# Kernel optimization log

Hardware: AMD Instinct MI355X
Metric: run time of the kernel (lower is better)

The kernel has to match this reference:

```python
import math
import jax, jax.numpy as jnp
from jax import lax

D_MODEL = 2048
BATCH = 1
SEQ = 8192
DEPTH = 4
DEC_BATCH = 8
DEC_SEQ = 2048

N_EVEN = (DEPTH + 1) // 2
N_ODD = DEPTH // 2
EPS = 1e-6
D_FF = 5632
POOL_WIDTH = D_MODEL // 2
POOL_WINDOWS = (2, 4, 8, 16)
N_POOL_GROUPS = len(POOL_WINDOWS)
POOL_GROUP = POOL_WIDTH // N_POOL_GROUPS
HYENA_WIDTH = D_MODEL - POOL_WIDTH
HYENA_EMB_BANDS = 16
HYENA_EMB_DIM = 1 + 2 * HYENA_EMB_BANDS
HYENA_FILTER_ORDER = 64
HYENA_FAST_DECAY = 0.3
HYENA_SLOW_DECAY = 1.5
HYENA_TARGET = 1e-2
AB_IN = POOL_WIDTH + 3 * HYENA_WIDTH
N_HEADS = 16
N_KV_HEADS = 4
HEAD_DIM = 128
GQA_GROUP = N_HEADS // N_KV_HEADS
WINDOW = 128
BLOCK = 128
QKV_OUT = (N_HEADS + 2 * N_KV_HEADS) * HEAD_DIM
N_BUCKETS = 32
MAX_DISTANCE = 128


def rmsnorm(x, g):
    xf = x.astype(jnp.float32)
    y = xf * lax.rsqrt(jnp.mean(xf * xf, axis=-1, keepdims=True) + EPS)
    return (y * g.astype(jnp.float32)).astype(x.dtype)


def swiglu(h, w_in, w_out):
    gate, up = jnp.split(h @ w_in, 2, axis=-1)
    return (jax.nn.silu(gate) * up) @ w_out


def multiscale_pool(u, w_grp, scale):
    B, L, _ = u.shape
    uf = u.astype(jnp.float32)
    cs = jnp.concatenate([jnp.zeros((B, 1, POOL_WIDTH), jnp.float32), jnp.cumsum(uf, axis=1)], axis=1)
    t = jnp.arange(L)
    outs = []
    for g, w in enumerate(POOL_WINDOWS):
        sl = slice(g * POOL_GROUP, (g + 1) * POOL_GROUP)
        lo = jnp.clip(t - w // 2, 0, L)
        hi = jnp.clip(t + w // 2, 0, L)
        csg = cs[..., sl]
        s = jnp.take(csg, hi, axis=1) - jnp.take(csg, lo, axis=1)
        mean = s / (hi - lo).astype(jnp.float32)[None, :, None]
        outs.append(mean - uf[..., sl])
    p = jnp.stack(outs, axis=2).astype(u.dtype)
    y = jnp.einsum('blgc,gcd->blgd', p, w_grp).reshape(B, L, POOL_WIDTH)
    return y * scale


def hyena_filters(L, w1, b1, w2, b2, w3, b3, w4, b4, freq):
    f32 = jnp.float32
    t = jnp.linspace(0.0, 1.0, L, dtype=f32)[:, None]
    w = 2.0 * math.pi * jnp.arange(L, dtype=f32)[:, None] / L
    f = jnp.linspace(1e-4, HYENA_EMB_BANDS - 1, HYENA_EMB_BANDS, dtype=f32)[None, :]
    z = jnp.concatenate([t, jnp.cos(f * w), -jnp.sin(f * w)], axis=-1)
    fr = freq.astype(f32)
    h = jnp.sin(fr * (z @ w1.astype(f32) + b1.astype(f32)))
    h = jnp.sin(fr * (h @ w2.astype(f32) + b2.astype(f32)))
    h = jnp.sin(fr * (h @ w3.astype(f32) + b3.astype(f32)))
    h = h @ w4.astype(f32) + b4.astype(f32)
    min_decay = math.log(HYENA_TARGET) / HYENA_SLOW_DECAY
    max_decay = math.log(HYENA_TARGET) / HYENA_FAST_DECAY
    deltas = jnp.linspace(min_decay, max_decay, HYENA_WIDTH, dtype=f32)
    decay = jnp.exp(-t * jnp.abs(deltas)[None, :])
    h_f = h[:, :HYENA_WIDTH] * decay
    h_b = h[:, HYENA_WIDTH:] * decay
    k = jnp.concatenate([h_f, jnp.zeros((1, HYENA_WIDTH), f32), h_b[:0:-1]], axis=0)
    return k / jnp.sum(jnp.abs(k), axis=0, keepdims=True)


def hyena(u, conv_w, conv_b, w1, b1, w2, b2, w3, b3, w4, b4, freq, d_bias):
    B, L, _ = u.shape
    up = jnp.pad(u, ((0, 0), (1, 1), (0, 0)))
    uc = up[:, :-2] * conv_w[0] + up[:, 1:-1] * conv_w[1] + up[:, 2:] * conv_w[2] + conv_b
    x0, x1, v = jnp.split(uc, 3, axis=-1)
    k = hyena_filters(L, w1, b1, w2, b2, w3, b3, w4, b4, freq)
    v = (v * x1).astype(jnp.float32)
    vf = jnp.fft.rfft(v, n=2 * L, axis=1)
    kf = jnp.fft.rfft(k, axis=0)
    y = jnp.fft.irfft(vf * kf[None], n=2 * L, axis=1)[:, :L] + v * d_bias.astype(jnp.float32)
    return (y * x0.astype(jnp.float32)).astype(u.dtype)


def t5_buckets(rel):
    nb = N_BUCKETS // 2
    max_exact = nb // 2
    ret = (rel > 0).astype(jnp.int32) * nb
    n = jnp.abs(rel)
    large = max_exact + (jnp.log(jnp.maximum(n, 1).astype(jnp.float32) / max_exact)
                         / math.log(MAX_DISTANCE / max_exact) * (nb - max_exact)).astype(jnp.int32)
    large = jnp.minimum(large, nb - 1)
    return ret + jnp.where(n < max_exact, n, large)


def windowed_gqa(h, w_qkv, w_o, sink, rel_bias):
    B, L, _ = h.shape
    nb = L // BLOCK
    q, k, v = jnp.split(h @ w_qkv, [N_HEADS * HEAD_DIM, (N_HEADS + N_KV_HEADS) * HEAD_DIM], axis=-1)
    q = q.reshape(B, nb, BLOCK, N_KV_HEADS, GQA_GROUP, HEAD_DIM)

    def band(t):
        t = t.reshape(B, L, N_KV_HEADS, HEAD_DIM)
        t = jnp.pad(t, ((0, 0), (BLOCK, BLOCK), (0, 0), (0, 0))).reshape(B, nb + 2, BLOCK, N_KV_HEADS, HEAD_DIM)
        return jnp.concatenate([t[:, :-2], t[:, 1:-1], t[:, 2:]], axis=2)

    kb, vb = band(k), band(v)
    s = jnp.einsum('bnqkgd,bnpkd->bnkgqp', q, kb).astype(jnp.float32) / math.sqrt(HEAD_DIM)
    qi = jnp.arange(BLOCK)[:, None]
    pj = jnp.arange(3 * BLOCK)[None, :] - BLOCK
    rel = pj - qi
    bias = rel_bias.astype(jnp.float32)[t5_buckets(rel)]
    bias = bias.transpose(2, 0, 1).reshape(N_KV_HEADS, GQA_GROUP, BLOCK, 3 * BLOCK)
    kpos = jnp.arange(nb)[:, None] * BLOCK + pj
    valid = (jnp.abs(rel) <= WINDOW)[None] & ((kpos >= 0) & (kpos < L))[:, None, :]
    s = jnp.where(valid[None, :, None, None], s + bias, -jnp.inf)
    sink_l = sink.astype(jnp.float32).reshape(1, 1, N_KV_HEADS, GQA_GROUP, 1, 1)
    m = jnp.maximum(jnp.max(s, axis=-1, keepdims=True), sink_l)
    p = jnp.exp(s - m)
    p = p / (jnp.sum(p, axis=-1, keepdims=True) + jnp.exp(sink_l - m))
    o = jnp.einsum('bnkgqp,bnpkd->bnqkgd', p.astype(h.dtype), vb).reshape(B, L, N_HEADS * HEAD_DIM)
    return o @ w_o


def trunk(x, p):
    for layer in range(DEPTH):
        x = x + 0.5 * swiglu(rmsnorm(x, p['norm_ffn1'][layer]), p['ffn1_wi'][layer], p['ffn1_wo'][layer])
        h = rmsnorm(x, p['norm_mix'][layer])
        i = layer // 2
        if layer % 2 == 0:
            u = h @ p['ab_w_in'][i]
            ua, ub = u[..., :POOL_WIDTH], u[..., POOL_WIDTH:]
            ya = multiscale_pool(ua, p['pool_w'][i], p['pool_scale'][i])
            yb = hyena(ub, p['hy_conv_w'][i], p['hy_conv_b'][i],
                       p['hy_ff_w1'][i], p['hy_ff_b1'][i], p['hy_ff_w2'][i], p['hy_ff_b2'][i],
                       p['hy_ff_w3'][i], p['hy_ff_b3'][i], p['hy_ff_w4'][i], p['hy_ff_b4'][i],
                       p['hy_freq'][i], p['hy_d'][i])
            x = x + jnp.concatenate([ya, yb], axis=-1) @ p['ab_w_out'][i]
        else:
            x = x + windowed_gqa(h, p['attn_w_qkv'][i], p['attn_w_o'][i], p['attn_sink'][i], p['rel_bias'])
        x = x + 0.5 * swiglu(rmsnorm(x, p['norm_ffn2'][layer]), p['ffn2_wi'][layer], p['ffn2_wo'][layer])
    return rmsnorm(x, p['norm_final'])


def setup_inputs(seed: int = 0) -> dict:
    key = jax.random.key(seed)
    ks = jax.random.split(key, 32)
    f32 = jnp.float32

    def nrm(k, shape, scale):
        return jax.random.normal(k, shape, f32) * scale

    def gain(k, shape):
        return 1.0 + 0.05 * jax.random.normal(k, shape, f32)

    return {
        'x_prompt': nrm(ks[0], (BATCH, SEQ, D_MODEL), 1.0),
        'x_sample': nrm(ks[1], (DEC_BATCH, DEC_SEQ, D_MODEL), 1.0),
        'norm_ffn1': gain(ks[2], (DEPTH, D_MODEL)),
        'ffn1_wi': nrm(ks[3], (DEPTH, D_MODEL, 2 * D_FF), D_MODEL ** -0.5),
        'ffn1_wo': nrm(ks[4], (DEPTH, D_FF, D_MODEL), D_FF ** -0.5),
        'norm_mix': gain(ks[5], (DEPTH, D_MODEL)),
        'ab_w_in': nrm(ks[6], (N_EVEN, D_MODEL, AB_IN), D_MODEL ** -0.5),
        'pool_w': nrm(ks[7], (N_EVEN, N_POOL_GROUPS, POOL_GROUP, POOL_GROUP), POOL_GROUP ** -0.5),
        'pool_scale': 1.0 + 0.1 * jax.random.normal(ks[8], (N_EVEN, POOL_WIDTH), f32),
        'hy_conv_w': nrm(ks[9], (N_EVEN, 3, 3 * HYENA_WIDTH), 3 ** -0.5),
        'hy_conv_b': nrm(ks[10], (N_EVEN, 3 * HYENA_WIDTH), 0.02),
        'hy_ff_w1': nrm(ks[11], (N_EVEN, HYENA_EMB_DIM, HYENA_FILTER_ORDER), HYENA_EMB_DIM ** -0.5),
        'hy_ff_b1': nrm(ks[12], (N_EVEN, HYENA_FILTER_ORDER), 0.1),
        'hy_ff_w2': nrm(ks[13], (N_EVEN, HYENA_FILTER_ORDER, HYENA_FILTER_ORDER), HYENA_FILTER_ORDER ** -0.5),
        'hy_ff_b2': nrm(ks[14], (N_EVEN, HYENA_FILTER_ORDER), 0.1),
        'hy_ff_w3': nrm(ks[15], (N_EVEN, HYENA_FILTER_ORDER, HYENA_FILTER_ORDER), HYENA_FILTER_ORDER ** -0.5),
        'hy_ff_b3': nrm(ks[16], (N_EVEN, HYENA_FILTER_ORDER), 0.1),
        'hy_ff_w4': nrm(ks[17], (N_EVEN, HYENA_FILTER_ORDER, 2 * HYENA_WIDTH), HYENA_FILTER_ORDER ** -0.5),
        'hy_ff_b4': nrm(ks[18], (N_EVEN, 2 * HYENA_WIDTH), 0.1),
        'hy_freq': 1.0 + 0.1 * jax.random.normal(ks[19], (N_EVEN, HYENA_FILTER_ORDER), f32),
        'hy_d': nrm(ks[20], (N_EVEN, HYENA_WIDTH), 1.0),
        'ab_w_out': nrm(ks[21], (N_EVEN, D_MODEL, D_MODEL), D_MODEL ** -0.5),
        'attn_w_qkv': nrm(ks[22], (N_ODD, D_MODEL, QKV_OUT), D_MODEL ** -0.5),
        'attn_w_o': nrm(ks[23], (N_ODD, N_HEADS * HEAD_DIM, D_MODEL), (N_HEADS * HEAD_DIM) ** -0.5),
# ... rest of the reference not shown
```

## Files before the change

### kernel.hip

```cpp
#include <hip/hip_runtime.h>
#include <cstdio>
#include <cstdint>

#ifndef MK_PER_PHASE
#define MK_PER_PHASE 0
#endif

#define LAS __attribute__((address_space(3)))
#define GAS __attribute__((address_space(1)))
typedef unsigned short bf16;
typedef short bf16x8 __attribute__((ext_vector_type(8)));
typedef float f32x4 __attribute__((ext_vector_type(4)));
typedef float f32x2 __attribute__((ext_vector_type(2)));
typedef unsigned u32x4 __attribute__((ext_vector_type(4)));
typedef unsigned u32x2 __attribute__((ext_vector_type(2)));
typedef float f32x16 __attribute__((ext_vector_type(16)));

constexpr int D = 2048, DFF = 5632, T = 24576, TP = 8192, LS = 2048, NSEQ_S = 8;
constexpr int NH = 16, NKV = 4, HD = 128, QKV = 3072, ABIN = 4096, PW = 1024, HW = 1024;
constexpr float EPS = 1e-6f;
constexpr int NPHASES = 32;

constexpr size_t SZ_WI = (size_t)2 * DFF * D * 2, SZ_WO = (size_t)D * DFF * 2;
constexpr size_t SZ_FFN = SZ_WI + SZ_WO;
// ... 76 lines not shown
    __syncthreads();
    if (threadIdx.x == 0) {
        unsigned* bar = b.bar;
        __builtin_amdgcn_s_waitcnt(0);
        unsigned nloc = b.st[0], nx = b.st[1];
        if (nloc == 0u) { xcd_barrier_complete(bar, b.x, nloc, nx); b.st[0] = nloc; b.st[1] = nx; }
        const unsigned old = xb_add(&bar[XB_XSUB(b.x)], 1u);
        const unsigned gen = old / nloc;
        if (old + 1u == (gen + 1u) * nloc) {
            __builtin_amdgcn_fence(__ATOMIC_RELEASE, "agent");
            asm volatile("s_waitcnt vmcnt(0)" ::: "memory");
            const unsigned og = xb_add(&bar[XB_TOP], 1u);
            const unsigned tg = og / nx;
            if (og + 1u == (tg + 1u) * nx) xb_add(&bar[XB_TOPGEN], 1u);
            else XB_SPIN(xb_ld(&bar[XB_TOPGEN]) == tg, bar);
            __builtin_amdgcn_fence(__ATOMIC_ACQUIRE, "agent");
            xb_add(&bar[XB_XGEN(b.x)], 1u);
            asm volatile("s_waitcnt vmcnt(0)" ::: "memory");
        } else {
            XB_SPIN(xb_ld(&bar[XB_XGEN(b.x)]) == gen, bar);
            __builtin_amdgcn_fence(__ATOMIC_ACQUIRE, "agent");
            asm volatile("s_waitcnt vmcnt(0)" ::: "memory");
        }
    }
    __syncthreads();
}

namespace pg8 {
constexpr int BM = 256, BK = 64, HALF = 128, HTB = HALF * BK * 2, STAGE_BYTES = 8 * HTB, NXCD = 8, WGM = 8;
__host__ __device__ __forceinline__ int lds_byte(int r, int c) { const int st = (r >> 4) * 2 + (c >> 5), rr = r & 15, cc = c & 31, ob = rr * 64 + cc * 2; return st * 1024 + (ob ^ (((ob >> 9) & 1) << 5)); }
__host__ __device__ __forceinline__ void stage_rc(int b, int& R, int& C) { const int st = b / 1024, sb = b % 1024, swz = sb ^ (((sb >> 9) & 1) << 5); R = (st >> 1) * 16 + swz / 64; C = (st & 1) * 32 + (swz % 64) / 2; }
__host__ __device__ __forceinline__ int perm32(int rho) { const int n = rho >> 4, i = rho & 15; return 8 * (i >> 2) + 4 * n + (i & 3); }
struct Unit { int pm, pn; };
struct Gemm { const bf16* A; const bf16* Bt; int M, N, K, lda, ldb, acs; int ktA = 0; };
struct StaticOrder {
    int nM, nN, nwg, G, c, wgm, rev;
    __device__ void init(int M, int N, int G_, int c_, int rev_ = 0) { nM = M / BM; nN = N / BM; nwg = nM * nN; G = G_; c = c_; wgm = (nN == 8) ? 4 : WGM; rev = rev_; }
    __device__ bool next(int i, Unit& u) const {
        const long L = (long)i * G + c; if (L >= nwg) return false;
        int wgid = (int)L; { const int q = nwg / NXCD, r = nwg % NXCD, xcd = wgid % NXCD, off = wgid / NXCD; wgid = (xcd < r ? xcd * (q + 1) : r * (q + 1) + (xcd - r) * q) + off; }
        const int nig = wgm * nN, gid = wgid / nig, fm = gid * wgm, gsz = (nM - fm) < wgm ? (nM - fm) : wgm;
        u.pm = fm + ((wgid % nig) % gsz); u.pn = (wgid % nig) / gsz; if (rev) u.pm = nM - 1 - u.pm; return true;
    }
};
template <class Epi, bool ALIGN_EPI>
__device__ __forceinline__ void gemm_phase(LAS unsigned char* lds, const Gemm g, const StaticOrder& S, const Epi& E, const int tid) {
    const int wid = __builtin_amdgcn_readfirstlane(tid >> 6), lane = tid & 63, wr = wid >> 2, wc = wid & 3, fr = lane & 15, fq = lane >> 4;
    const int K = g.K, nt = K / BK;
    unsigned voffA[2], voffB[2];
#pragma unroll
    for (int i = 0; i < 2; ++i) { int R, C; stage_rc(tid * 16 + i * 8192, R, C); const int Rb = (R & ~31) + perm32(R & 31);
        voffA[i] = (unsigned)(R * g.lda + C) * 2u; voffB[i] = (unsigned)(Rb * g.ldb + C) * 2u; }
    const size_t kstep = (size_t)(BK * 2), kstepA = g.ktA ? (size_t)g.ktA : kstep;
    const size_t hstepA = (size_t)HALF * g.lda * 2, hstepB = (size_t)HALF * g.ldb * 2;
    const size_t tstepA = g.ktA ? (size_t)g.ktA * (size_t)nt : 2 * hstepA, tstepB = 2 * hstepB;
    const unsigned ldsw = (unsigned)wid * 1024u;
    const int aoff = lds_byte(wr * 64 + fr, fq * 8), boff = lds_byte(wc * 32 + fr, fq * 8);
#define PG8_SA(b, h) (((b) * 2 + (h)) * HTB)
#define PG8_SB(b, h) ((4 + (b) * 2 + (h)) * HTB)
#define PG8_STAGE(bufoff, gbase, voff) do { _Pragma("unroll") for (int _i = 0; _i < 2; ++_i) \
        __builtin_amdgcn_global_load_lds((const unsigned*)((const char*)(gbase) + (voff)[_i]), (LAS unsigned*)(lds + (bufoff) + ldsw + _i * 8192), 16, 0, 0); } while (0)
#define PG8_LDA(dst, b, h) do { _Pragma("unroll") for (int m = 0; m < 4; ++m) _Pragma("unroll") for (int k = 0; k < 2; ++k) dst[m][k] = *(const LAS bf16x8*)(lds + PG8_SA(b, h) + aoff + m * 2048 + k * 1024); } while (0)
#define PG8_LDB(dst, b, h) do { _Pragma("unroll") for (int n = 0; n < 2; ++n) _Pragma("unroll") for (int k = 0; k < 2; ++k) dst[n][k] = *(const LAS bf16x8*)(lds + PG8_SB(b, h) + boff + n * 2048 + k * 1024); } while (0)
#define PG8_MMA(ai, bj, At, Bt) do { __builtin_amdgcn_s_setprio(1); _Pragma("unroll") for (int m = 0; m < 4; ++m) _Pragma("unroll") for (int n = 0; n < 2; ++n) _Pragma("unroll") for (int k = 0; k < 2; ++k) \
        acc[ai][bj][m][n] = __builtin_amdgcn_mfma_f32_16x16x32_bf16(Bt[n][k], At[m][k], acc[ai][bj][m][n], 0, 0, 0); __builtin_amdgcn_s_setprio(0); } while (0)
#define PG8_WAIT_V(n) asm volatile("s_waitcnt vmcnt(" #n ")" ::: "memory")
#define PG8_WAIT_L(n) asm volatile("s_waitcnt lgkmcnt(" #n ")" ::: "memory")
#define PG8_BAR __builtin_amdgcn_s_barrier()
#define PG8_SCHED __builtin_amdgcn_sched_barrier(0)
    Unit cur, nxt; int ui = 0; int rs_pm = -1;
    if (!S.next(0, cur)) return;
    f32x4 acc[2][2][4][2];
#pragma unroll
    for (int a = 0; a < 2; ++a)
#pragma unroll
        for (int b = 0; b < 2; ++b)
#pragma unroll
            for (int m = 0; m < 4; ++m)
#pragma unroll
                for (int n = 0; n < 2; ++n) acc[a][b][m][n] = (f32x4){0.f, 0.f, 0.f, 0.f};
    bf16x8 At[4][2], B0[2][2], B1[2][2];
    const char* cA = (const char*)g.A + (size_t)cur.pm * tstepA + (size_t)cur.pn * g.acs; const char* cB = (const char*)g.Bt + (size_t)cur.pn * tstepB;
    PG8_STAGE(PG8_SB(0, 0), cB, voffB); PG8_STAGE(PG8_SB(0, 1), cB + hstepB, voffB); PG8_STAGE(PG8_SA(0, 0), cA, voffA); PG8_STAGE(PG8_SA(0, 1), cA + hstepA, voffA);
    if (wr == 1) PG8_BAR;
    PG8_WAIT_V(2); PG8_BAR;
    PG8_STAGE(PG8_SB(1, 0), cB + kstep, voffB); PG8_STAGE(PG8_SA(1, 0), cA + kstepA, voffA); PG8_STAGE(PG8_SB(1, 1), cB + hstepB + kstep, voffB);
    PG8_WAIT_V(6); PG8_BAR;
    for (;;) {
        const bool has_next = S.next(ui + 1, nxt);
        const char* nA = has_next ? (const char*)g.A + (size_t)nxt.pm * tstepA + (size_t)nxt.pn * g.acs : cA; const char* nB = has_next ? (const char*)g.Bt + (size_t)nxt.pn * tstepB : cB;
        for (int t = 0; t < nt; t += 2) {
            const bool last = (t == nt - 2);
            const char* a1 = cA + (size_t)(t + 1) * kstepA;
            const char* a2 = last ? nA : cA + (size_t)(t + 2) * kstepA; const char* b2 = last ? nB : cB + (size_t)(t + 2) * kstep;
            const char* a3 = a2 + kstepA; const char* b3 = b2 + kstep;
            PG8_LDB(B0, 0, 0); PG8_LDB(B1, 0, 1); PG8_SCHED; PG8_LDA(At, 0, 0); PG8_STAGE(PG8_SA(1, 1), a1 + hstepA, voffA);
            PG8_WAIT_V(8); PG8_WAIT_L(0); PG8_BAR; PG8_MMA(0, 0, At, B0); PG8_MMA(0, 1, At, B1); PG8_BAR; PG8_SCHED;
            PG8_LDA(At, 0, 1); PG8_STAGE(PG8_SB(0, 0), b2, voffB); PG8_STAGE(PG8_SB(0, 1), b2 + hstepB, voffB); PG8_STAGE(PG8_SA(0, 0), a2, voffA);
            PG8_WAIT_V(8); PG8_WAIT_L(0); PG8_BAR; PG8_MMA(1, 0, At, B0); PG8_MMA(1, 1, At, B1); PG8_BAR; PG8_SCHED;
            PG8_LDB(B0, 1, 0); PG8_LDB(B1, 1, 1); PG8_SCHED; PG8_LDA(At, 1, 0); PG8_STAGE(PG8_SA(0, 1), a2 + hstepA, voffA);
            PG8_WAIT_V(8); PG8_WAIT_L(0); PG8_BAR; PG8_MMA(0, 0, At, B0); PG8_MMA(0, 1, At, B1); PG8_BAR; PG8_SCHED;
            PG8_LDA(At, 1, 1); PG8_STAGE(PG8_SB(1, 0), b3, voffB); PG8_STAGE(PG8_SB(1, 1), b3 + hstepB, voffB); PG8_STAGE(PG8_SA(1, 0), a3, voffA);
            PG8_WAIT_V(8); PG8_WAIT_L(0); PG8_BAR; PG8_MMA(1, 0, At, B0); PG8_MMA(1, 1, At, B1); PG8_BAR; PG8_SCHED;
        }
        if constexpr (ALIGN_EPI) { if (wr == 0) PG8_BAR; }
        E(acc, cur, wr, wc, lds, rs_pm);
        if (!has_next) break;
        cur = nxt; cA = nA; cB = nB; ++ui;
        if constexpr (ALIGN_EPI) { if (wr == 1) PG8_BAR; }
    }
    PG8_WAIT_V(0);
    if constexpr (!ALIGN_EPI) { if (wr == 0) PG8_BAR; }
    PG8_BAR;
#undef PG8_SA
#undef PG8_SB
#undef PG8_STAGE
#undef PG8_LDA
#undef PG8_LDB
#undef PG8_MMA
#undef PG8_WAIT_V
#undef PG8_WAIT_L
#undef PG8_BAR
#undef PG8_SCHED
}

__device__ __forceinline__ u32x4 zero_frag() { unsigned z_ = 0u; asm volatile("" : "+v"(z_)); return (u32x4){z_, z_, z_, z_}; }
__device__ __forceinline__ void zero_acc(f32x4& a, u32x4& zb) { asm volatile("" : "+v"(zb));
    a = __builtin_amdgcn_mfma_f32_16x16x32_bf16(__builtin_bit_cast(bf16x8, zb), __builtin_bit_cast(bf16x8, zb), (f32x4){0.f, 0.f, 0.f, 0.f}, 0, 0, 0); }
// ... 218 lines not shown
            asm volatile("s_waitcnt lgkmcnt(0)" ::: "memory"); }
        bf16x8 pa0, pa1, pa2, pa3;
#define ATT_PK4(P, BASE, OUT) do { unsigned a0 = cvt_pk_bf16(P[BASE + 0], P[BASE + 1]), a1 = cvt_pk_bf16(P[BASE + 2], P[BASE + 3]);   \
        unsigned b0 = cvt_pk_bf16(P[BASE + 4], P[BASE + 5]), b1 = cvt_pk_bf16(P[BASE + 6], P[BASE + 7]);                              \
        auto r0 = __builtin_amdgcn_permlane32_swap(a0, b0, false, false); auto r1 = __builtin_amdgcn_permlane32_swap(a1, b1, false, false); \
        u32x4 w = {r0[0], r1[0], r0[1], r1[1]}; OUT = __builtin_bit_cast(bf16x8, w); } while (0)
        ATT_PK4(p0, 0, pa0); ATT_PK4(p0, 8, pa1); ATT_PK4(p1, 0, pa2); ATT_PK4(p1, 8, pa3);
#undef ATT_PK4
        { const int vb = vb0 + b * SHM_V;
          pv_one<0>(o[0], vb, pa0, pa1, pa2, pa3); pv_one<1>(o[1], vb, pa0, pa1, pa2, pa3); pv_one<2>(o[2], vb, pa0, pa1, pa2, pa3); pv_one<3>(o[3], vb, pa0, pa1, pa2, pa3); }
        }
        if (j < jlast) { asm volatile("s_waitcnt vmcnt(0)" ::: "memory"); ATT_SWRITE(b ^ 1); }
        __syncthreads();
    }
    l_reg += __builtin_amdgcn_exp2f(sink2 - m_reg);
    if (hi == 0) wsc[r32] = l_reg; asm volatile("s_waitcnt lgkmcnt(0)" ::: "memory");
    bf16* Ow = AMIXb + (size_t)(q0 + qa * 32) * D + head * 128 + r32;
#pragma unroll
    for (int r = 0; r < 16; ++r) { const int orow = crow(r, hi); const float rl = __builtin_amdgcn_rcpf(wsc[orow]);
#pragma unroll
        for (int d0 = 0; d0 < 4; ++d0) Ow[(size_t)orow * D + d0 * 32] = (bf16)f2bf(o[d0][r] * rl); }
    asm volatile("s_waitcnt lgkmcnt(0)" ::: "memory");
#undef ATT_TKEY
#undef ATT_SLOAD
#undef ATT_SWRITE
}
}

struct Args { const float* in[30]; float* out; unsigned char* ws; int ph_lo, ph_hi; };
typedef const Args __attribute__((address_space(4)))* KArgs;
enum { I_XP = 0, I_XS, I_NF1, I_F1WI, I_F1WO, I_NMIX, I_ABIN, I_POOLW, I_POOLS, I_HCW, I_HCB, I_HW1, I_HB1, I_HW2, I_HB2, I_HW3, I_HB3, I_HW4, I_HB4, I_HFREQ, I_HD,
       I_ABOUT, I_WQKV, I_WO, I_SINK, I_RELB, I_NF2, I_F2WI, I_F2WO, I_NFIN };

struct Mat { const float* src; const float* gain; bf16* dst; int K, N, srcN, swi; };
constexpr int NMAT = 34;
__device__ __forceinline__ Mat get_mat(KArgs a, int mi) {
    Mat m; m.gain = nullptr; m.swi = 0;
    unsigned char* ws = a->ws;
    if (mi < 16) { const int l = mi >> 2, w = mi & 3; unsigned char* fb = ws + WS_W + (size_t)(l * 2 + (w >> 1)) * SZ_FFN;
        if ((w & 1) == 0) { m.src = a->in[(w >> 1) ? I_F2WI : I_F1WI] + (size_t)l * D * 2 * DFF; m.gain = a->in[(w >> 1) ? I_NF2 : I_NF1] + l * D; m.dst = (bf16*)fb; m.K = D; m.N = 2 * DFF; m.srcN = 2 * DFF; m.swi = 1; }
        else { m.src = a->in[(w >> 1) ? I_F2WO : I_F1WO] + (size_t)l * DFF * D; m.dst = (bf16*)(fb + SZ_WI); m.K = DFF; m.N = D; m.srcN = D; }
        return m; }
    mi -= 16;
    if (mi < 10) { const int i = mi / 5, w = mi % 5; unsigned char* mb = ws + WS_WMIX + (size_t)i * SZ_MIX;
        if (w == 0) { m.src = a->in[I_ABIN] + (size_t)i * D * ABIN; m.gain = a->in[I_NMIX] + (2 * i) * D; m.dst = (bf16*)mb; m.K = D; m.N = ABIN; m.srcN = ABIN; }
        else if (w == 1) { m.src = a->in[I_ABOUT] + (size_t)i * D * D; m.dst = (bf16*)(mb + SZ_ABIN); m.K = D; m.N = D; m.srcN = D; }
        else if (w == 2) { m.src = a->in[I_WQKV] + (size_t)i * D * QKV; m.gain = a->in[I_NMIX] + (2 * i + 1) * D; m.dst = (bf16*)(mb + SZ_ABIN + SZ_DD + SZ_POOL); m.K = D; m.N = QKV; m.srcN = QKV; }
        else if (w == 3) { m.src = a->in[I_WO] + (size_t)i * D * D; m.dst = (bf16*)(mb + SZ_ABIN + SZ_DD + SZ_POOL + SZ_QKV); m.K = D; m.N = D; m.srcN = D; }
        else { m.src = a->in[I_POOLW] + (size_t)i * 4 * 65536; m.dst = (bf16*)(mb + SZ_ABIN + SZ_DD); m.K = 256; m.N = 256; m.srcN = 256; }
        return m; }
    mi -= 10;
    { const int i = mi / 3, gq = 1 + mi % 3; unsigned char* mb = ws + WS_WMIX + (size_t)i * SZ_MIX;
      m.src = a->in[I_POOLW] + (size_t)(i * 4 + gq) * 65536; m.dst = (bf16*)(mb + SZ_ABIN + SZ_DD) + (size_t)gq * 65536; m.K = 256; m.N = 256; m.srcN = 256; }
    return m;
}
constexpr int NMAT_USED = 32;

__device__ __forceinline__ void cvt_item(const Mat& mt, int item, int lane) {
    const int nblk = mt.N / 64, kb = item / nblk, nb = item % nblk, k0 = 64 * kb, n0 = 64 * nb;
    int s0 = n0;
    if (mt.swi) { const int pn = n0 >> 8, half = (n0 >> 7) & 1, jj = n0 & 127; s0 = half * DFF + 128 * pn + jj; }
    const int kg = lane >> 4, nq = lane & 15;
    const float* src = mt.src + (size_t)(k0 + 16 * kg) * mt.srcN + s0 + 4 * nq;
    f32x4 v[16];
#pragma unroll
    for (int i = 0; i < 16; ++i) v[i] = *(const f32x4*)(src + (size_t)i * mt.srcN);
    if (mt.gain) { const f32x4* g4 = (const f32x4*)(mt.gain + k0 + 16 * kg);
#pragma unroll
        for (int q = 0; q < 4; ++q) { const f32x4 g = g4[q];
#pragma unroll
            for (int x = 0; x < 4; ++x) v[4 * q + x] = v[4 * q + x] * g[x]; } }
    bf16* dst = mt.dst + (size_t)(n0 + 4 * nq) * mt.K + k0 + 16 * kg;
#pragma unroll
    for (int e = 0; e < 4; ++e)
#pragma unroll
        for (int h = 0; h < 2; ++h) { u32x4 o;
            o.x = cvt_pk_bf16(v[8 * h + 0][e], v[8 * h + 1][e]); o.y = cvt_pk_bf16(v[8 * h + 2][e], v[8 * h + 3][e]);
            o.z = cvt_pk_bf16(v[8 * h + 4][e], v[8 * h + 5][e]); o.w = cvt_pk_bf16(v[8 * h + 6][e], v[8 * h + 7][e]);
            *(u32x4*)(dst + (size_t)e * mt.K + 8 * h) = o; }
}


__device__ __forceinline__ int mat_slot(int mi) {
    return 0;
    if (mi < 16) { const int l = mi >> 2, w = mi & 3; return l == 0 ? 0 : (l == 1 ? 1 : (l == 2 ? (w < 2 ? 0 : 2) : 2)); }
    if (mi < 26) { const int i = (mi - 16) / 5, w = (mi - 16) % 5; if (i == 0) return (w == 2 || w == 3) ? 1 : 0; return w == 0 ? 0 : ((w == 1 || w == 4) ? 1 : 2); }
    return mi < 29 ? 0 : 1;
}
__device__ __forceinline__ void cvt_slot(KArgs ka, int slot, int wv, int nw, int lane) {
    int mi = -1; Mat mt; long base = 0; int cnt = 0;
    for (long it = wv; ; it += nw) {
        while (it >= base + cnt) { base += cnt; cnt = 0; do { ++mi; } while (mi < NMAT_USED && mat_slot(mi) != slot); if (mi >= NMAT_USED) break; mt = get_mat(ka, mi); cnt = (mt.K / 64) * (mt.N / 64); }
        if (mi >= NMAT_USED) break;
        cvt_item(mt, (int)(it - base), lane);
    }
}

__device__ __forceinline__ void filter_job(KArgs a, int jb, LAS float* sm, int tid) {
    const int i = jb / 320, r = jb % 320, lsel = r < 256 ? 0 : 1, tile = lsel ? r - 256 : r, L = lsel ? LS : TP, j0 = tile * 32;
    LAS float* zb = sm; LAS float* ha = sm + 32 * 36; LAS float* hb = ha + 32 * 64;
    const float* w1 = a->in[I_HW1] + i * 33 * 64; const float* b1 = a->in[I_HB1] + i * 64; const float* w2 = a->in[I_HW2] + i * 4096; const float* b2 = a->in[I_HB2] + i * 64;
    const float* w3 = a->in[I_HW3] + i * 4096; const float* b3 = a->in[I_HB3] + i * 64; const float* w4 = a->in[I_HW4] + (size_t)i * 64 * 2048; const float* b4 = a->in[I_HB4] + i * 2048;
    const float* fq = a->in[I_HFREQ] + i * 64;
    const int jj = tid >> 4, og = tid & 15;
    { const int j = j0 + jj; const float wj = 6.283185307179586f * (float)j / (float)L; const float fb = 1e-4f + (float)og * ((15.0f - 1e-4f) / 15.0f); const float ang = fb * wj;
      zb[jj * 36 + 1 + og] = cosf(ang); zb[jj * 36 + 17 + og] = -sinf(ang); if (og == 0) zb[jj * 36] = (float)j / (float)(L - 1); }
    __syncthreads();
    { float acc[4];
#pragma unroll
      for (int q = 0; q < 4; ++q) acc[q] = b1[og * 4 + q];
#pragma unroll 3
      for (int e = 0; e < 33; ++e) { const float z = zb[jj * 36 + e]; const f32x4 w = *(const f32x4*)(w1 + e * 64 + og * 4);
// ... 215 lines not shown
    const int lo = args.ph_lo, hi = args.ph_hi;
#define RUN(k) (lo <= (k) && (k) < hi)
#if MK_PER_PHASE
#define SEAM(k) do { } while (0)
#else
#define SEAM(k) do { if (RUN(k) && RUN((k) + 1)) xcd_barrier(bar); } while (0)
#endif
    int ph = 0;

    if (RUN(ph)) { PHASE_IDS
        for (int step = 0; step < 2; ++step) {
            if ((step == 0) != ((blockIdx.x & 1) != 0)) {
                for (int jb = blockIdx.x; jb < 640; jb += G) filter_job(ka, jb, (LAS float*)lds, tid);
            } else {
        for (int m = gw; m < T; m += NGW) {
            const float* xr = (m < TP) ? ka->in[I_XP] + (size_t)m * D : ka->in[I_XS] + (size_t)(m - TP) * D;
            const f32x4* x4 = (const f32x4*)xr + lane; float ss = 0.f; u32x2* o = (u32x2*)(XB + (size_t)m * D) + lane;
#pragma unroll
            for (int j = 0; j < 8; ++j) { const f32x4 v = x4[64 * j]; ss += (v[0] * v[0] + v[1] * v[1]) + (v[2] * v[2] + v[3] * v[3]); o[64 * j] = (u32x2){pk2(v[0], v[1]), pk2(v[2], v[3])}; }
            ss = wave_sum(ss);
            if (lane < 32) PART[(size_t)m * 32 + lane] = lane == 0 ? ss : 0.f;
        }
        cvt_slot(ka, 0, gw, NGW, lane);
            }
        }
    }
    SEAM(ph); ++ph;

    for (int l = 0; l < 4; ++l) {
        const int ib = l >> 1;
        for (int f = 0; f < 3; ++f) {
            if (f != 1) {
                if (RUN(ph)) { PHASE_IDS
                    unsigned char* fw = ws + WS_W + (size_t)(l * 2 + (f >> 1)) * SZ_FFN; pg8::Gemm g{XB, (const bf16*)fw, T, 2 * DFF, D, D, D, 0}; pg8::StaticOrder S; S.init(T, 2 * DFF, G, (int)blockIdx.x);
                    pg8::EpiSwiGLU E{HB, PART};
                    pg8::gemm_phase<pg8::EpiSwiGLU, true>(lds, g, S, E, tid);
                }
                SEAM(ph); ++ph;
                if (RUN(ph)) { PHASE_IDS
                    unsigned char* fw = ws + WS_W + (size_t)(l * 2 + (f >> 1)) * SZ_FFN; pg8::Gemm g{HB, (const bf16*)(fw + SZ_WI), T, D, DFF, 64, DFF, 0, 256 * 64 * 2}; pg8::StaticOrder S; S.init(T, D, G, (int)blockIdx.x, 1);
                    pg8::EpiResid E{XB, PART, 0.5f};
                    pg8::gemm_phase<pg8::EpiResid, true>(lds, g, S, E, tid);
                }
                SEAM(ph); ++ph;
            } else {
                const bool even = (l & 1) == 0;
                if (RUN(ph)) { PHASE_IDS
                    const int N = even ? ABIN : QKV; unsigned char* mixw = ws + WS_WMIX + (size_t)ib * SZ_MIX;
                    pg8::Gemm g{XB, (const bf16*)(even ? mixw : mixw + SZ_ABIN + SZ_DD + SZ_POOL), T, N, D, D, D, 0}; pg8::StaticOrder S; S.init(T, N, G, (int)blockIdx.x);
                    pg8::EpiScale E{HB, N, PART};
                    pg8::gemm_phase<pg8::EpiScale, true>(lds, g, S, E, tid);
                }
                SEAM(ph); ++ph;
                if (even) {
                    if (RUN(ph)) { PHASE_IDS
                        { const bf16* KT0 = (const bf16*)(ws + WS_KT + (size_t)ib * SZ_KT1); bf16* R0 = (bf16*)(ws + WS_R);
                          for (int tile = blockIdx.x; tile < 5120; tile += G) {
                              if (tile < 4096) r_transpose_tile(KT0, R0, TP, tile, (LAS unsigned short*)lds, tid);
                              else r_transpose_tile(KT0 + (size_t)2 * TP * 1024, R0 + (size_t)2 * TP * 1024, LS, tile - 4096, (LAS unsigned short*)lds, tid); } }
                        const float* cw = ka->in[I_HCW] + (size_t)ib * 3 * 3072; const float* cb = ka->in[I_HCB] + (size_t)ib * 3072;
                        bf16* VVT = (bf16*)(ws + WS_VVT);
                        LAS unsigned* vvl = (LAS unsigned*)lds;
                        for (int tile = blockIdx.x; tile < T / 32; tile += G) {
                          const int tok0 = tile * 32; int s0, L; seq_of(tok0, s0, L);
                          {
                            const int gq = wave & 3, th = wave >> 2, ck = gq * 32 + (lane & 31), c = ck * 8, tlocA = 16 * th + 8 * (lane >> 5), tA = tok0 + tlocA, tlA = tA - s0;
                            const u32x4 z = (u32x4){0u, 0u, 0u, 0u};
                            { const int hw = 1 << gq; float S[8] = {0, 0, 0, 0, 0, 0, 0, 0};
                              const bf16* ua = HB + (size_t)s0 * ABIN + c;
#define PREP_ROW(r) (((r) >= 0 && (r) < L) ? *(const u32x4*)(ua + (size_t)(r) * ABIN) : z)
#define PREP_ACC(S, v, sg) do { S[0] += sg bflo(v.x); S[1] += sg bfhi(v.x); S[2] += sg bflo(v.y); S[3] += sg bfhi(v.y); S[4] += sg bflo(v.z); S[5] += sg bfhi(v.z); S[6] += sg bflo(v.w); S[7] += sg bfhi(v.w); } while (0)
                              u32x4 vc[8], vin[7], vout[7];
#pragma unroll
                              for (int j = 0; j < 8; ++j) vc[j] = *(const u32x4*)(ua + (size_t)(tlA + j) * ABIN);
#pragma unroll
                              for (int j = 0; j < 7; ++j) { vin[j] = PREP_ROW(tlA + j + hw); vout[j] = PREP_ROW(tlA + j - hw); }
                              for (int q = 0; q < 2 * hw; ++q) { const u32x4 v = PREP_ROW(tlA - hw + q); PREP_ACC(S, v, +); }
#pragma unroll
                              for (int j = 0; j < 8; ++j) { const int tl = tlA + j; const int lo_ = max(tl - hw, 0), hi_ = min(tl + hw, L); const float inv = 1.0f / (float)(hi_ - lo_);
                                  const u32x4 v = vc[j];
                                  u32x4 o; o.x = pk2(S[0] * inv - bflo(v.x), S[1] * inv - bfhi(v.x)); o.y = pk2(S[2] * inv - bflo(v.y), S[3] * inv - bfhi(v.y));
                                  o.z = pk2(S[4] * inv - bflo(v.z), S[5] * inv - bfhi(v.z)); o.w = pk2(S[6] * inv - bflo(v.w), S[7] * inv - bfhi(v.w));
// ... 25 lines not shown
#pragma unroll
                                        for (int e = 0; e < 8; ++e) x1k[j][e] = uc[e]; }
                                    else { u32x4 o; o.x = pk2(uc[0] * x1k[j][0], uc[1] * x1k[j][1]); o.y = pk2(uc[2] * x1k[j][2], uc[3] * x1k[j][3]); o.z = pk2(uc[4] * x1k[j][4], uc[5] * x1k[j][5]); o.w = pk2(uc[6] * x1k[j][6], uc[7] * x1k[j][7]);
                                        *(u32x4*)(VVB + orow) = o; LAS unsigned* dl = vvl + (tlocA + j) * 513 + ck * 4; dl[0] = o.x; dl[1] = o.y; dl[2] = o.z; dl[3] = o.w; } } }
                          }
                          __syncthreads();
                          { int l2_ = lane; asm volatile("" : "+v"(l2_)); const LAS unsigned short* vs = (const LAS unsigned short*)vvl; const int tt = l2_ & 31, cp = l2_ >> 5;
                            for (int k = 0; k < 64; ++k) { const int c = 2 * (wave * 64 + k) + cp; VVT[(size_t)c * T + tok0 + tt] = vs[tt * 1026 + c]; } }
                          __syncthreads();
                        }
                    }
                    SEAM(ph); ++ph;
                    if (RUN(ph)) {
                        { PHASE_IDS
                        { unsigned char* mixw = ws + WS_WMIX + (size_t)ib * SZ_MIX; pg8::Gemm g{PB, (const bf16*)(mixw + SZ_ABIN + SZ_DD), T, 1024, 256, 1024, 256, 512}; pg8::StaticOrder S; S.init(T, 1024, G, (int)blockIdx.x);
                          pg8::EpiColScale E{AMIX, D, ka->in[I_POOLS] + ib * 1024};
                          pg8::gemm_phase<pg8::EpiColScale, true>(lds, g, S, E, tid); }
                        }
                        { PHASE_IDS
                        for (int it = (int)blockIdx.x; it < 512; it += G) {
                            if (it < 256) { if (it & 1) conv_item<true, 1>(ws, ka, ib, it >> 1, 0, lds, tid, lane, wave); else conv_item<true, 0>(ws, ka, ib, it >> 1, 0, lds, tid, lane, wave); }
                            else conv_item<false, 2>(ws, ka, ib, (it - 256) >> 1, (it - 256) & 1, lds, tid, lane, wave); }
                        }
                    }
                    SEAM(ph); ++ph;
                } else {
                    if (RUN(ph)) { PHASE_IDS
                        int tab_key = -1;
                        for (int u = blockIdx.x; u < 1536; u += G) att::attn_unit(HB, AMIX, ka->in[I_SINK] + ib * 16, ka->in[I_RELB], u, lds, tid, lane, wave, tab_key);
                    }
                    SEAM(ph); ++ph;
                }
                if (RUN(ph)) { PHASE_IDS
                    unsigned char* mixw = ws + WS_WMIX + (size_t)ib * SZ_MIX; pg8::Gemm g{AMIX, (const bf16*)(even ? mixw + SZ_ABIN : mixw + SZ_ABIN + SZ_DD + SZ_POOL + SZ_QKV), T, D, D, D, D, 0}; pg8::StaticOrder S; S.init(T, D, G, (int)blockIdx.x, 1);
                    pg8::EpiResid E{XB, PART, 1.0f};
                    pg8::gemm_phase<pg8::EpiResid, true>(lds, g, S, E, tid);
                }
                SEAM(ph); ++ph;
            }
        }
    }
    if (RUN(ph)) { PHASE_IDS
        const float* gn = ka->in[I_NFIN];
        for (int m = gw; m < T; m += NGW) {
            float s = lane < 32 ? PART[(size_t)m * 32 + lane] : 0.f; s = wave_sum(s); const float rs = 1.0f / sqrtf(s * (1.0f / D) + EPS);
            f32x4* x4 = (f32x4*)(OUT + (size_t)m * D) + lane; const f32x4* g4 = (const f32x4*)gn + lane; const u32x2* xb2 = (const u32x2*)(XB + (size_t)m * D) + lane;
#pragma unroll
            for (int j = 0; j < 8; ++j) { const u32x2 xw = xb2[64 * j]; const f32x4 v = (f32x4){bflo(xw.x), bfhi(xw.x), bflo(xw.y), bfhi(xw.y)}, gg = g4[64 * j]; x4[64 * j] = v * rs * gg; }
        }
    }
#undef RUN
#undef SEAM
}

extern "C" void kernel_launch(void* const* d_in, const int* in_sizes, int n_in, void* d_out, int out_size, void* d_ws, size_t ws_size, hipStream_t stream) {
    static int grid = 0;
    if (grid == 0) {
        if (n_in != 30 || out_size != T * D || ws_size < WS_END) { fprintf(stderr, "kernel_launch: unexpected shapes (n_in %d, out %d, ws %zu < %zu)\n", n_in, out_size, ws_size, (size_t)WS_END); grid = -1; return; }
        int dev = 0, cus = 0, per_cu = 0;
        if (hipGetDevice(&dev) != hipSuccess || hipDeviceGetAttribute(&cus, hipDeviceAttributeMultiprocessorCount, dev) != hipSuccess) { grid = -1; return; }
        if (hipFuncSetAttribute((const void*)fwd_kernel, hipFuncAttributeMaxDynamicSharedMemorySize, LDS_BYTES) != hipSuccess) { fprintf(stderr, "kernel_launch: hipFuncSetAttribute failed\n"); grid = -1; return; }
        if (hipOccupancyMaxActiveBlocksPerMultiprocessor(&per_cu, (const void*)fwd_kernel, 512, LDS_BYTES) != hipSuccess || per_cu < 1) { fprintf(stderr, "kernel_launch: occupancy query reports %d\n", per_cu); }
        (void)hipGetLastError();
        grid = cus;
    }
    if (grid < 0) return;
    (void)hipMemsetAsync((char*)d_ws + WS_CTL, 0, CTL_BYTES, stream);
// ... 11 lines not shown
```

Baseline: 14.36 ms.

## Store GEMM weight matrices in 256x64 tiled layout for contiguous B-tile loads

Weight conversion now writes the bf16 weight matrices (except the pooling matrices) in blocks of 256 rows by 64 K-columns stored contiguously. The GEMM gains a K-tile stride for B (ktB), so each B stage load reads a contiguous 32 KB block instead of 256 rows strided by K. The aim is to cut TLB and DRAM row-locality costs on weight streaming, as was already done for the A operand. It relies on the conversion layout and the staging offsets agreeing exactly. A mismatch would corrupt every GEMM result.

```diff
diff --git a/kernel.hip b/kernel.hip
--- a/kernel.hip
+++ b/kernel.hip
@@ -132,7 +132,7 @@
 __host__ __device__ __forceinline__ void stage_rc(int b, int& R, int& C) { const int st = b / 1024, sb = b % 1024, swz = sb ^ (((sb >> 9) & 1) << 5); R = (st >> 1) * 16 + swz / 64; C = (st & 1) * 32 + (swz % 64) / 2; }
 __host__ __device__ __forceinline__ int perm32(int rho) { const int n = rho >> 4, i = rho & 15; return 8 * (i >> 2) + 4 * n + (i & 3); }
 struct Unit { int pm, pn; };
-struct Gemm { const bf16* A; const bf16* Bt; int M, N, K, lda, ldb, acs; int ktA = 0; };
+struct Gemm { const bf16* A; const bf16* Bt; int M, N, K, lda, ldb, acs; int ktA = 0, ktB = 0; };
 struct StaticOrder {
     int nM, nN, nwg, G, c, wgm, rev;
     __device__ void init(int M, int N, int G_, int c_, int rev_ = 0) { nM = M / BM; nN = N / BM; nwg = nM * nN; G = G_; c = c_; wgm = (nN == 8) ? 4 : WGM; rev = rev_; }
@@ -151,9 +151,9 @@
 #pragma unroll
     for (int i = 0; i < 2; ++i) { int R, C; stage_rc(tid * 16 + i * 8192, R, C); const int Rb = (R & ~31) + perm32(R & 31);
         voffA[i] = (unsigned)(R * g.lda + C) * 2u; voffB[i] = (unsigned)(Rb * g.ldb + C) * 2u; }
-    const size_t kstep = (size_t)(BK * 2), kstepA = g.ktA ? (size_t)g.ktA : kstep;
+    const size_t kstep = (size_t)(BK * 2), kstepA = g.ktA ? (size_t)g.ktA : kstep, kstepB = g.ktB ? (size_t)g.ktB : kstep;
     const size_t hstepA = (size_t)HALF * g.lda * 2, hstepB = (size_t)HALF * g.ldb * 2;
-    const size_t tstepA = g.ktA ? (size_t)g.ktA * (size_t)nt : 2 * hstepA, tstepB = 2 * hstepB;
+    const size_t tstepA = g.ktA ? (size_t)g.ktA * (size_t)nt : 2 * hstepA, tstepB = g.ktB ? (size_t)g.ktB * (size_t)nt : 2 * hstepB;
     const unsigned ldsw = (unsigned)wid * 1024u;
     const int aoff = lds_byte(wr * 64 + fr, fq * 8), boff = lds_byte(wc * 32 + fr, fq * 8);
 #define PG8_SA(b, h) (((b) * 2 + (h)) * HTB)
@@ -184,7 +184,7 @@
     PG8_STAGE(PG8_SB(0, 0), cB, voffB); PG8_STAGE(PG8_SB(0, 1), cB + hstepB, voffB); PG8_STAGE(PG8_SA(0, 0), cA, voffA); PG8_STAGE(PG8_SA(0, 1), cA + hstepA, voffA);
     if (wr == 1) PG8_BAR;
     PG8_WAIT_V(2); PG8_BAR;
-    PG8_STAGE(PG8_SB(1, 0), cB + kstep, voffB); PG8_STAGE(PG8_SA(1, 0), cA + kstepA, voffA); PG8_STAGE(PG8_SB(1, 1), cB + hstepB + kstep, voffB);
+    PG8_STAGE(PG8_SB(1, 0), cB + kstepB, voffB); PG8_STAGE(PG8_SA(1, 0), cA + kstepA, voffA); PG8_STAGE(PG8_SB(1, 1), cB + hstepB + kstepB, voffB);
     PG8_WAIT_V(6); PG8_BAR;
     for (;;) {
         const bool has_next = S.next(ui + 1, nxt);
@@ -192,8 +192,8 @@
         for (int t = 0; t < nt; t += 2) {
             const bool last = (t == nt - 2);
             const char* a1 = cA + (size_t)(t + 1) * kstepA;
-            const char* a2 = last ? nA : cA + (size_t)(t + 2) * kstepA; const char* b2 = last ? nB : cB + (size_t)(t + 2) * kstep;
-            const char* a3 = a2 + kstepA; const char* b3 = b2 + kstep;
+            const char* a2 = last ? nA : cA + (size_t)(t + 2) * kstepA; const char* b2 = last ? nB : cB + (size_t)(t + 2) * kstepB;
+            const char* a3 = a2 + kstepA; const char* b3 = b2 + kstepB;
             PG8_LDB(B0, 0, 0); PG8_LDB(B1, 0, 1); PG8_SCHED; PG8_LDA(At, 0, 0); PG8_STAGE(PG8_SA(1, 1), a1 + hstepA, voffA);
             PG8_WAIT_V(8); PG8_WAIT_L(0); PG8_BAR; PG8_MMA(0, 0, At, B0); PG8_MMA(0, 1, At, B1); PG8_BAR; PG8_SCHED;
             PG8_LDA(At, 0, 1); PG8_STAGE(PG8_SB(0, 0), b2, voffB); PG8_STAGE(PG8_SB(0, 1), b2 + hstepB, voffB); PG8_STAGE(PG8_SA(0, 0), a2, voffA);
@@ -478,10 +478,10 @@
 enum { I_XP = 0, I_XS, I_NF1, I_F1WI, I_F1WO, I_NMIX, I_ABIN, I_POOLW, I_POOLS, I_HCW, I_HCB, I_HW1, I_HB1, I_HW2, I_HB2, I_HW3, I_HB3, I_HW4, I_HB4, I_HFREQ, I_HD,
        I_ABOUT, I_WQKV, I_WO, I_SINK, I_RELB, I_NF2, I_F2WI, I_F2WO, I_NFIN };
 
-struct Mat { const float* src; const float* gain; bf16* dst; int K, N, srcN, swi; };
+struct Mat { const float* src; const float* gain; bf16* dst; int K, N, srcN, swi, tiled; };
 constexpr int NMAT = 34;
 __device__ __forceinline__ Mat get_mat(KArgs a, int mi) {
-    Mat m; m.gain = nullptr; m.swi = 0;
+    Mat m; m.gain = nullptr; m.swi = 0; m.tiled = 1;
     unsigned char* ws = a->ws;
     if (mi < 16) { const int l = mi >> 2, w = mi & 3; unsigned char* fb = ws + WS_W + (size_t)(l * 2 + (w >> 1)) * SZ_FFN;
         if ((w & 1) == 0) { m.src = a->in[(w >> 1) ? I_F2WI : I_F1WI] + (size_t)l * D * 2 * DFF; m.gain = a->in[(w >> 1) ? I_NF2 : I_NF1] + l * D; m.dst = (bf16*)fb; m.K = D; m.N = 2 * DFF; m.srcN = 2 * DFF; m.swi = 1; }
@@ -493,11 +493,11 @@
         else if (w == 1) { m.src = a->in[I_ABOUT] + (size_t)i * D * D; m.dst = (bf16*)(mb + SZ_ABIN); m.K = D; m.N = D; m.srcN = D; }
         else if (w == 2) { m.src = a->in[I_WQKV] + (size_t)i * D * QKV; m.gain = a->in[I_NMIX] + (2 * i + 1) * D; m.dst = (bf16*)(mb + SZ_ABIN + SZ_DD + SZ_POOL); m.K = D; m.N = QKV; m.srcN = QKV; }
         else if (w == 3) { m.src = a->in[I_WO] + (size_t)i * D * D; m.dst = (bf16*)(mb + SZ_ABIN + SZ_DD + SZ_POOL + SZ_QKV); m.K = D; m.N = D; m.srcN = D; }
-        else { m.src = a->in[I_POOLW] + (size_t)i * 4 * 65536; m.dst = (bf16*)(mb + SZ_ABIN + SZ_DD); m.K = 256; m.N = 256; m.srcN = 256; }
+        else { m.src = a->in[I_POOLW] + (size_t)i * 4 * 65536; m.dst = (bf16*)(mb + SZ_ABIN + SZ_DD); m.K = 256; m.N = 256; m.srcN = 256; m.tiled = 0; }
         return m; }
     mi -= 10;
     { const int i = mi / 3, gq = 1 + mi % 3; unsigned char* mb = ws + WS_WMIX + (size_t)i * SZ_MIX;
-      m.src = a->in[I_POOLW] + (size_t)(i * 4 + gq) * 65536; m.dst = (bf16*)(mb + SZ_ABIN + SZ_DD) + (size_t)gq * 65536; m.K = 256; m.N = 256; m.srcN = 256; }
+      m.src = a->in[I_POOLW] + (size_t)(i * 4 + gq) * 65536; m.dst = (bf16*)(mb + SZ_ABIN + SZ_DD) + (size_t)gq * 65536; m.K = 256; m.N = 256; m.srcN = 256; m.tiled = 0; }
     return m;
 }
 constexpr int NMAT_USED = 32;
@@ -516,14 +516,16 @@
         for (int q = 0; q < 4; ++q) { const f32x4 g = g4[q];
 #pragma unroll
             for (int x = 0; x < 4; ++x) v[4 * q + x] = v[4 * q + x] * g[x]; } }
-    bf16* dst = mt.dst + (size_t)(n0 + 4 * nq) * mt.K + k0 + 16 * kg;
+    const size_t rstep = mt.tiled ? (size_t)64 : (size_t)mt.K;
+    bf16* dst = mt.tiled ? mt.dst + (((size_t)(nb >> 2) * (size_t)(mt.K / 64) + kb) * 256 + (nb & 3) * 64 + 4 * nq) * 64 + 16 * kg
+                         : mt.dst + (size_t)(n0 + 4 * nq) * mt.K + k0 + 16 * kg;
 #pragma unroll
     for (int e = 0; e < 4; ++e)
 #pragma unroll
         for (int h = 0; h < 2; ++h) { u32x4 o;
             o.x = cvt_pk_bf16(v[8 * h + 0][e], v[8 * h + 1][e]); o.y = cvt_pk_bf16(v[8 * h + 2][e], v[8 * h + 3][e]);
             o.z = cvt_pk_bf16(v[8 * h + 4][e], v[8 * h + 5][e]); o.w = cvt_pk_bf16(v[8 * h + 6][e], v[8 * h + 7][e]);
-            *(u32x4*)(dst + (size_t)e * mt.K + 8 * h) = o; }
+            *(u32x4*)(dst + (size_t)e * rstep + 8 * h) = o; }
 }
 
 
@@ -805,13 +807,13 @@
         for (int f = 0; f < 3; ++f) {
             if (f != 1) {
                 if (RUN(ph)) { PHASE_IDS
-                    unsigned char* fw = ws + WS_W + (size_t)(l * 2 + (f >> 1)) * SZ_FFN; pg8::Gemm g{XB, (const bf16*)fw, T, 2 * DFF, D, D, D, 0}; pg8::StaticOrder S; S.init(T, 2 * DFF, G, (int)blockIdx.x);
+                    unsigned char* fw = ws + WS_W + (size_t)(l * 2 + (f >> 1)) * SZ_FFN; pg8::Gemm g{XB, (const bf16*)fw, T, 2 * DFF, D, D, 64, 0, 0, 256 * 64 * 2}; pg8::StaticOrder S; S.init(T, 2 * DFF, G, (int)blockIdx.x);
                     pg8::EpiSwiGLU E{HB, PART};
                     pg8::gemm_phase<pg8::EpiSwiGLU, true>(lds, g, S, E, tid);
                 }
                 SEAM(ph); ++ph;
                 if (RUN(ph)) { PHASE_IDS
-                    unsigned char* fw = ws + WS_W + (size_t)(l * 2 + (f >> 1)) * SZ_FFN; pg8::Gemm g{HB, (const bf16*)(fw + SZ_WI), T, D, DFF, 64, DFF, 0, 256 * 64 * 2}; pg8::StaticOrder S; S.init(T, D, G, (int)blockIdx.x, 1);
+                    unsigned char* fw = ws + WS_W + (size_t)(l * 2 + (f >> 1)) * SZ_FFN; pg8::Gemm g{HB, (const bf16*)(fw + SZ_WI), T, D, DFF, 64, 64, 0, 256 * 64 * 2, 256 * 64 * 2}; pg8::StaticOrder S; S.init(T, D, G, (int)blockIdx.x, 1);
                     pg8::EpiResid E{XB, PART, 0.5f};
                     pg8::gemm_phase<pg8::EpiResid, true>(lds, g, S, E, tid);
                 }
@@ -820,7 +822,7 @@
                 const bool even = (l & 1) == 0;
                 if (RUN(ph)) { PHASE_IDS
                     const int N = even ? ABIN : QKV; unsigned char* mixw = ws + WS_WMIX + (size_t)ib * SZ_MIX;
-                    pg8::Gemm g{XB, (const bf16*)(even ? mixw : mixw + SZ_ABIN + SZ_DD + SZ_POOL), T, N, D, D, D, 0}; pg8::StaticOrder S; S.init(T, N, G, (int)blockIdx.x);
+                    pg8::Gemm g{XB, (const bf16*)(even ? mixw : mixw + SZ_ABIN + SZ_DD + SZ_POOL), T, N, D, D, 64, 0, 0, 256 * 64 * 2}; pg8::StaticOrder S; S.init(T, N, G, (int)blockIdx.x);
                     pg8::EpiScale E{HB, N, PART};
                     pg8::gemm_phase<pg8::EpiScale, true>(lds, g, S, E, tid);
                 }
@@ -912,7 +914,7 @@
                     SEAM(ph); ++ph;
                 }
                 if (RUN(ph)) { PHASE_IDS
-                    unsigned char* mixw = ws + WS_WMIX + (size_t)ib * SZ_MIX; pg8::Gemm g{AMIX, (const bf16*)(even ? mixw + SZ_ABIN : mixw + SZ_ABIN + SZ_DD + SZ_POOL + SZ_QKV), T, D, D, D, D, 0}; pg8::StaticOrder S; S.init(T, D, G, (int)blockIdx.x, 1);
+                    unsigned char* mixw = ws + WS_WMIX + (size_t)ib * SZ_MIX; pg8::Gemm g{AMIX, (const bf16*)(even ? mixw + SZ_ABIN : mixw + SZ_ABIN + SZ_DD + SZ_POOL + SZ_QKV), T, D, D, D, 64, 0, 0, 256 * 64 * 2}; pg8::StaticOrder S; S.init(T, D, G, (int)blockIdx.x, 1);
                     pg8::EpiResid E{XB, PART, 1.0f};
                     pg8::gemm_phase<pg8::EpiResid, true>(lds, g, S, E, tid);
                 }
```

After: 14.31 ms, median of 2. No clear change (-0.3%).
